# Performance work log

Hardware: AMD Instinct MI355X
Metric: run time of the kernel (lower is better)

## Reference

```python
"""Hybrid diffusion / flow-matching backbone step: parallel head groups per layer
(GQA attention with qk-RMSNorm and 2-D axial rotary | short gated conv | multi-scale
pooling), each branch SiLU-gated (Mamba-block style), one combined input projection,
one output projection, adaLN shift/scale/gate modulation, context as an un-noised prefix.

Inputs:
  x_prompt (BATCH, SEQ, D_MODEL)            context tokens of new requests (group i)
  x_sample (DEC_BATCH, DEC_SEQ, D_MODEL)    noisy latent grid tokens (group ii)
  cache_k  (DEC_BATCH, DEPTH, PAST_LEN, N_KV_HEADS, HEAD_DIM)  cached context keys (qk-normed, no rotary)
  cache_v  (DEC_BATCH, DEPTH, PAST_LEN, N_KV_HEADS, HEAD_DIM)  cached context values
  c        (DEC_BATCH, D_MODEL)             conditioning vector of latent requests
  c_ctx    (D_MODEL,)                       learned constant conditioning of context tokens
  weights (stacked over DEPTH)
Output tuple:
  (y_prompt (BATCH, SEQ, D_MODEL),
   y_sample (DEC_BATCH, DEC_SEQ, D_MODEL),
   new_k    (BATCH, DEPTH, SEQ, N_KV_HEADS, HEAD_DIM),
   new_v    (BATCH, DEPTH, SEQ, N_KV_HEADS, HEAD_DIM))
"""
import jax, jax.numpy as jnp
from jax import lax
import numpy as np

D_MODEL = 1024
BATCH = 16
SEQ = 256
DEPTH = 2
DEC_BATCH = 4
DEC_SEQ = 2048
PAST_LEN = 256

GRID_W = 64
N_HEADS = 8
N_KV_HEADS = 2
HEAD_DIM = D_MODEL // 16
ATTN_W = N_HEADS * HEAD_DIM
KV_W = N_KV_HEADS * HEAD_DIM
CONV_W = D_MODEL // 4
POOL_W = D_MODEL // 4
POOL_WINDOWS = (2, 4, 8, 16)
POOL_GROUP = POOL_W // len(POOL_WINDOWS)
MIX_W = ATTN_W + CONV_W + POOL_W
SPLIT_SIZES = (ATTN_W, KV_W, KV_W, ATTN_W, CONV_W, CONV_W, CONV_W, CONV_W, POOL_W, POOL_W)
IN_W = sum(SPLIT_SIZES)
SPLIT_IDX = [int(i) for i in np.cumsum(SPLIT_SIZES)[:-1]]
CONV_K = 3
ROPE_THETA = 10000.0
Q_BLOCK = 128
EPS = 1e-6


def _rmsnorm(x, g):
    xf = x.astype(jnp.float32)
    y = xf * lax.rsqrt(jnp.mean(xf * xf, axis=-1, keepdims=True) + EPS)
    return (y * g.astype(jnp.float32)).astype(x.dtype)


def _rope_angles(n):
    rows = n // GRID_W
    row = jnp.repeat(jnp.arange(rows), GRID_W).astype(jnp.float32)
    col = jnp.tile(jnp.arange(GRID_W), rows).astype(jnp.float32)
    half = HEAD_DIM // 2
    inv = 1.0 / (ROPE_THETA ** (jnp.arange(0, half, 2, dtype=jnp.float32) / half))
    return row[:, None] * inv, col[:, None] * inv


def _rot(x, ang):
    xf = x.astype(jnp.float32)
    x1, x2 = jnp.split(xf, 2, axis=-1)
    cs = jnp.cos(ang)[None, :, None, :]
    sn = jnp.sin(ang)[None, :, None, :]
    return jnp.concatenate([x1 * cs - x2 * sn, x2 * cs + x1 * sn], axis=-1).astype(x.dtype)


def _apply_rope(x, angs):
    half = HEAD_DIM // 2
    return jnp.concatenate([_rot(x[..., :half], angs[0]), _rot(x[..., half:], angs[1])], axis=-1)


def _attend(q, k, v):
    B, S, H, D = q.shape
    KV = k.shape[2]
    G = H // KV
    nb = S // Q_BLOCK
    qb = q.reshape(B, nb, Q_BLOCK, KV, G, D).transpose(1, 0, 2, 3, 4, 5)
    scale = HEAD_DIM ** -0.5

    def one(qblk):
        s = jnp.einsum('bqkgd,btkd->bkgqt', qblk, k).astype(jnp.float32) * scale
        p = jax.nn.softmax(s, axis=-1)
        return jnp.einsum('bkgqt,btkd->bqkgd', p.astype(v.dtype), v)

    o = lax.map(one, qb)
    return o.transpose(1, 0, 2, 3, 4, 5).reshape(B, S, H * D)


def _short_conv(x, w, b):
    n = x.shape[1]
    xp = jnp.pad(x, ((0, 0), (1, 1), (0, 0)))
    return xp[:, 0:n] * w[0] + xp[:, 1:n + 1] * w[1] + xp[:, 2:n + 2] * w[2] + b


def _pool_mix(u, w_pool, scale):
    n = u.shape[1]
    uf = u.astype(jnp.float32)
    cs = jnp.concatenate([jnp.zeros_like(uf[:, :1]), jnp.cumsum(uf, axis=1)], axis=1)
    t = jnp.arange(n)
    outs = []
    for gi, win in enumerate(POOL_WINDOWS):
        sl = slice(gi * POOL_GROUP, (gi + 1) * POOL_GROUP)
        lo = jnp.clip(t - win // 2, 0, n - 1)
        hi = jnp.clip(t - win // 2 + win - 1, 0, n - 1)
        cnt = (hi - lo + 1).astype(jnp.float32)
        d = (cs[:, hi + 1, sl] - cs[:, lo, sl]) / cnt[None, :, None] - uf[:, :, sl]
        outs.append(jnp.einsum('bnc,cd->bnd', d.astype(u.dtype), w_pool[gi]))
    return jnp.concatenate(outs, axis=-1) * scale


def _layer(x, mod, norm_g, w_in, q_g, k_g, conv_w, conv_b, pool_w, pool_scale, w_out,
           angs, ctx_k, ctx_v):
    B, n, _ = x.shape
    shift, scl, gate = jnp.split(mod, 3, axis=-1)
    xn = _rmsnorm(x, norm_g) * (1 + scl) + shift
    proj = xn @ w_in
    q, k, v, z_a, h_c, b_c, c_c, z_c, u_p, z_p = jnp.split(proj, SPLIT_IDX, axis=-1)
    q = _rmsnorm(q.reshape(B, n, N_HEADS, HEAD_DIM), q_g)
    k = _rmsnorm(k.reshape(B, n, N_KV_HEADS, HEAD_DIM), k_g)
    v = v.reshape(B, n, N_KV_HEADS, HEAD_DIM)
    if angs is None:
        k_all, v_all = k, v
    else:
        q = _apply_rope(q, angs)
        k_all = jnp.concatenate([_apply_rope(k, angs), ctx_k], axis=1)
        v_all = jnp.concatenate([v, ctx_v], axis=1)
    attn = _attend(q, k_all, v_all) * jax.nn.silu(z_a)
    conv = b_c * _short_conv(c_c * h_c, conv_w, conv_b) * jax.nn.silu(z_c)
    pool = _pool_mix(u_p, pool_w, pool_scale) * jax.nn.silu(z_p)
    out = jnp.concatenate([attn, conv, pool], axis=-1) @ w_out
    return x + gate * out, k, v


def setup_inputs(seed: int = 0) -> dict:
    key = jax.random.key(seed)
    ks = jax.random.split(key, 20)
    f32 = jnp.float32
    nrm = lambda k, shape, s: jax.random.normal(k, shape, f32) * s
    return {
        "x_prompt": nrm(ks[0], (BATCH, SEQ, D_MODEL), 1.0),
        "x_sample": nrm(ks[1], (DEC_BATCH, DEC_SEQ, D_MODEL), 1.0),
        "cache_k": nrm(ks[2], (DEC_BATCH, DEPTH, PAST_LEN, N_KV_HEADS, HEAD_DIM), 1.0),
        "cache_v": nrm(ks[3], (DEC_BATCH, DEPTH, PAST_LEN, N_KV_HEADS, HEAD_DIM), 1.0),
        "c": nrm(ks[4], (DEC_BATCH, D_MODEL), 1.0),
        "c_ctx": nrm(ks[5], (D_MODEL,), 1.0),
        "norm_g": 1.0 + nrm(ks[6], (DEPTH, D_MODEL), 0.05),
        "w_ada": nrm(ks[7], (DEPTH, D_MODEL, 3 * D_MODEL), 0.5 * D_MODEL ** -0.5),
        "b_ada": nrm(ks[8], (DEPTH, 3 * D_MODEL), 0.02),
        "w_in": nrm(ks[9], (DEPTH, D_MODEL, IN_W), D_MODEL ** -0.5),
        "q_norm_g": 1.0 + nrm(ks[10], (DEPTH, HEAD_DIM), 0.05),
        "k_norm_g": 1.0 + nrm(ks[11], (DEPTH, HEAD_DIM), 0.05),
        "conv_w": nrm(ks[12], (DEPTH, CONV_K, CONV_W), CONV_K ** -0.5),
        "conv_b": nrm(ks[13], (DEPTH, CONV_W), 0.02),
        "pool_w": nrm(ks[14], (DEPTH, len(POOL_WINDOWS), POOL_GROUP, POOL_GROUP), POOL_GROUP ** -0.5),
        "pool_scale": 1.0 + nrm(ks[15], (DEPTH, POOL_W), 0.1),
        "w_out": nrm(ks[16], (DEPTH, MIX_W, D_MODEL), MIX_W ** -0.5),
        "final_g": 1.0 + nrm(ks[17], (D_MODEL,), 0.05),
    }


def reference(x_prompt, x_sample, cache_k, cache_v, c, c_ctx, norm_g, w_ada, b_ada, w_in,
              q_norm_g, k_norm_g, conv_w, conv_b, pool_w, pool_scale, w_out, final_g):
    h = x_prompt
    new_ks, new_vs = [], []
    for l in range(DEPTH):
        mod = (jax.nn.silu(c_ctx) @ w_ada[l] + b_ada[l])[None, None, :]
        h, k_l, v_l = _layer(h, mod, norm_g[l], w_in[l], q_norm_g[l], k_norm_g[l], conv_w[l],
                             conv_b[l], pool_w[l], pool_scale[l], w_out[l], None, None, None)
        new_ks.append(k_l)
        new_vs.append(v_l)
    y_prompt = _rmsnorm(h, final_g)
    new_k = jnp.stack(new_ks, axis=1)
    new_v = jnp.stack(new_vs, axis=1)

    angs = _rope_angles(x_sample.shape[1])
    z = x_sample
    for l in range(DEPTH):
        mod = (jax.nn.silu(c) @ w_ada[l] + b_ada[l])[:, None, :]
        z, _, _ = _layer(z, mod, norm_g[l], w_in[l], q_norm_g[l], k_norm_g[l], conv_w[l],
                         conv_b[l], pool_w[l], pool_scale[l], w_out[l], angs,
                         cache_k[:, l], cache_v[:, l])
    y_sample = _rmsnorm(z, final_g)
    return (y_prompt, y_sample, new_k, new_v)
```

## Files before the change

kernel.hip:

```cpp
#include <hip/hip_runtime.h>
#include <hip/hip_cooperative_groups.h>
#include <cstdint>
#include <cstdio>
namespace cg = cooperative_groups;

#define LAS __attribute__((address_space(3)))
typedef unsigned short bf16_t;
typedef short bf16x8 __attribute__((ext_vector_type(8)));
typedef short s16x4 __attribute__((ext_vector_type(4)));
typedef float f32x4 __attribute__((ext_vector_type(4)));
typedef float f32x16 __attribute__((ext_vector_type(16)));
typedef unsigned u32x4 __attribute__((ext_vector_type(4)));
typedef unsigned u32x2 __attribute__((ext_vector_type(2)));

constexpr int NTOK = 12288, NCTX = 4096, DM = 1024, INW = 2816;
constexpr size_t OUT_NK = 12582912, OUT_NV = 13631488;
constexpr float EPSF = 1e-6f;
constexpr float QSCALE = 0.125f * 1.4426950408889634f;

struct Params {
    const float *x_prompt, *x_sample, *cache_k, *cache_v, *c, *c_ctx, *norm_g, *w_ada, *b_ada, *w_in, *q_g, *k_g, *conv_w, *conv_b,
        *pool_w, *pool_scale, *w_out, *final_g;
    float* out;
    unsigned* bar;
    float* modv;
    float* rope;
    bf16_t* WinT;
    bf16_t* WoutT;
    bf16_t* PoolT;
    bf16_t* kc;
    bf16_t* vc;
    float* h;
    bf16_t* xn;
    bf16_t* proj;
    bf16_t* mix;
    int use_cg;
    int pad;
};

__device__ __forceinline__ unsigned pk_bf16(float lo, float hi) {
    unsigned r;
    asm("v_cvt_pk_bf16_f32 %0, %1, %2" : "=v"(r) : "v"(lo), "v"(hi));
    return r;
}
__device__ __forceinline__ float bf_lo(unsigned u) { return __uint_as_float(u << 16); }
__device__ __forceinline__ float bf_hi(unsigned u) { return __uint_as_float(u & 0xffff0000u); }
__device__ __forceinline__ float silu_f(float z) { return z / (1.0f + __expf(-z)); }
__device__ __forceinline__ float max3_f(float a, float b, float c) { float r; asm("v_max3_f32 %0, %1, %2, %3" : "=v"(r) : "v"(a), "v"(b), "v"(c)); return r; }
__device__ __forceinline__ int otid() { int t = threadIdx.x; asm volatile("" : "+v"(t)); return t; }

#define XB_TMO 128
#define XB_XCNT(j) (256 + 64 * (j))
#define XB_XSUB(j) (1280 + 64 * (j))
#define XB_XGEN(j) (2304 + 64 * (j))
#define XB_TOP 3328
#define XB_TOPGEN 3392
#define XCD_BAR_WORDS 3456
#define XB_SPIN_CAP (1u << 20)

__device__ __forceinline__ unsigned xb_ld(unsigned* p) { return __hip_atomic_load(p, __ATOMIC_RELAXED, __HIP_MEMORY_SCOPE_AGENT); }
__device__ __forceinline__ unsigned xb_add(unsigned* p, unsigned v) { return __hip_atomic_fetch_add(p, v, __ATOMIC_RELAXED, __HIP_MEMORY_SCOPE_AGENT); }
__device__ __forceinline__ unsigned xb_xcc_id() { return (unsigned)__builtin_amdgcn_s_getreg((3 << 11) | 20) & 0xFu; }
#define XB_SPIN(cond, bar)                                                   \
    do {                                                                     \
        unsigned _sp = 0;                                                    \
        while (cond) {                                                       \
            __builtin_amdgcn_s_sleep(1);                                     \
            if ((++_sp & 255u) == 0u) {                                      \
                if (xb_ld(&(bar)[XB_TMO])) break;                            \
                if (_sp > XB_SPIN_CAP) { atomicAdd(&(bar)[XB_TMO], 1u); break; } \
            }                                                                \
        }                                                                    \
    } while (0)

struct XcdBarrier {
    unsigned* bar;
    unsigned x;
    volatile LAS unsigned* st;
};

__device__ __forceinline__ XcdBarrier xcd_barrier_post(unsigned* bar, volatile LAS unsigned* st) {
    XcdBarrier b;
    b.bar = bar;
    b.x = xb_xcc_id();
    b.st = st;
    if (threadIdx.x == 0) (void)xb_add(&bar[XB_XCNT(b.x)], 1u);
    return b;
}
__device__ __forceinline__ void xcd_barrier_complete(unsigned* bar, unsigned x, unsigned& nloc, unsigned& nx) {
    const unsigned G = gridDim.x * gridDim.y * gridDim.z;
    unsigned sum, cnt, mine, sp = 0u;
    for (;;) {
        sum = 0u; cnt = 0u; mine = 0u;
#pragma unroll
        for (unsigned j = 0; j < 16; ++j) {
            const unsigned c = xb_ld(&bar[XB_XCNT(j)]);
            sum += c; cnt += (c > 0u) ? 1u : 0u; mine = (j == x) ? c : mine;
        }
        if (sum == G) break;
        __builtin_amdgcn_s_sleep(1);
// ... 99 lines not shown
}

__device__ __forceinline__ void phase_prep(const Params& p, unsigned char* smem) {
    for (int it = (int)gridDim.x - 1 - (int)blockIdx.x; it < 192; it += gridDim.x) prep_mod_item(p, it, smem);
    const int NTI = 2 * 11 * 16, NTO = 2 * 4 * 16;
    for (int it = blockIdx.x; it < NTI + NTO; it += gridDim.x) {
        if (it < NTI) {
            const int l = it / 176, r = it % 176, kt = r / 11, nt = r % 11;
            prep_transpose_item(p.w_in + (size_t)l * 1024 * INW, p.WinT + (size_t)l * INW * 1024, INW, kt * 64, nt * 256);
        } else {
            const int t = it - NTI, l = t / 64, r = t % 64, kt = r / 4, nt = r % 4;
            prep_transpose_item(p.w_out + (size_t)l * 1024 * 1024, p.WoutT + (size_t)l * 1024 * 1024, 1024, kt * 64, nt * 256);
        }
    }
    const int gsz = gridDim.x * 256;
    for (int i = blockIdx.x * 256 + otid(); i < 131072; i += gsz) {
        const int which = i >> 16, j4 = (i & 65535) * 4;
        const int d = j4 & 63, t = (j4 >> 6) & 255, kvh = (j4 >> 14) & 1, bl = j4 >> 15;
        const size_t si = ((size_t)(bl * 256 + t) * 2 + kvh) * 64 + d;
        const f32x4 v = *(const f32x4*)((which ? p.cache_v : p.cache_k) + si);
        u32x2 w;
        w.x = pk_bf16(v[0], v[1]);
        w.y = pk_bf16(v[2], v[3]);
        *(u32x2*)((which ? p.vc : p.kc) + j4) = w;
    }
    for (int j = blockIdx.x * 256 + otid(); j < 32768; j += gsz) {
        const int cc = j & 63, d = (j >> 6) & 63, lg = j >> 12;
        const float v = p.pool_w[((size_t)lg * 64 + cc) * 64 + d];
        p.PoolT[j] = (bf16_t)(pk_bf16(v, 0.f) & 0xffffu);
    }
    for (int j = blockIdx.x * 256 + otid(); j < 1024; j += gsz) {
        const int a = j & 15, r = j >> 4;
        const float inv = 1.0f / powf(10000.0f, (float)(2 * a) / 32.0f);
        const float ang = (float)r * inv;
        const float kf = rintf(ang * 0.15915494309189535f);
        float rr = fmaf(-kf, 6.2831854820251465f, ang);
        rr = fmaf(-kf, -1.7484555e-7f, rr);
        p.rope[j] = cosf(rr);
        p.rope[1024 + j] = sinf(rr);
    }
}

__device__ __forceinline__ float wave_sum(float v) {
#pragma unroll
    for (int o = 32; o >= 1; o >>= 1) v += __shfl_xor(v, o);
    return v;
}

__device__ __forceinline__ void phase_xn(const Params& p, int layer) {
    const int tid = otid(), lane = tid & 63, wave = tid >> 6;
    const int nw = gridDim.x * 4, w = blockIdx.x * 4 + wave;
    for (int t0 = w * 6; t0 < NTOK; t0 += nw * 6) {
        f32x4 x[6][4];
#pragma unroll
        for (int u = 0; u < 6; ++u) {
            const int tok = t0 + u;
            const float* src = layer == 0 ? (tok < NCTX ? p.x_prompt + (size_t)tok * DM : p.x_sample + (size_t)(tok - NCTX) * DM) : p.h + (size_t)tok * DM;
#pragma unroll
            for (int i = 0; i < 4; ++i) x[u][i] = *(const f32x4*)(src + i * 256 + lane * 4);
        }
#pragma unroll
        for (int u = 0; u < 6; ++u) {
            const int tok = t0 + u;
            const int v = tok < NCTX ? 0 : 1 + ((tok - NCTX) >> 11);
            const float* mv = p.modv + (size_t)(layer * 5 + v) * 3072;
            float ss = 0.f;
#pragma unroll
            for (int i = 0; i < 4; ++i) ss += x[u][i][0] * x[u][i][0] + x[u][i][1] * x[u][i][1] + x[u][i][2] * x[u][i][2] + x[u][i][3] * x[u][i][3];
            ss = wave_sum(ss);
            const float rstd = rsqrtf(ss * (1.0f / 1024.0f) + EPSF);
#pragma unroll
            for (int i = 0; i < 4; ++i) {
                const int k = i * 256 + lane * 4;
                const f32x4 g = *(const f32x4*)(p.norm_g + layer * 1024 + k);
                const f32x4 sh = *(const f32x4*)(mv + k);
                const f32x4 sc = *(const f32x4*)(mv + 1024 + k);
                float o[4];
#pragma unroll
                for (int e = 0; e < 4; ++e) o[e] = x[u][i][e] * rstd * g[e] * (1.0f + sc[e]) + sh[e];
                u32x2 wv;
                wv.x = pk_bf16(o[0], o[1]);
                wv.y = pk_bf16(o[2], o[3]);
                *(u32x2*)(p.xn + (size_t)tok * DM + k) = wv;
            }
        }
    }
}

__device__ __forceinline__ void phase_final(const Params& p) {
    const int tid = otid(), lane = tid & 63, wave = tid >> 6;
    const int nw = gridDim.x * 4, w = blockIdx.x * 4 + wave;
    f32x4 g[4];
#pragma unroll
    for (int i = 0; i < 4; ++i) g[i] = *(const f32x4*)(p.final_g + i * 256 + lane * 4);
    for (int t0 = w * 6; t0 < NTOK; t0 += nw * 6) {
        f32x4 x[6][4];
#pragma unroll
        for (int u = 0; u < 6; ++u)
#pragma unroll
            for (int i = 0; i < 4; ++i) x[u][i] = *(const f32x4*)(p.out + (size_t)(t0 + u) * DM + i * 256 + lane * 4);
#pragma unroll
        for (int u = 0; u < 6; ++u) {
            float* row = p.out + (size_t)(t0 + u) * DM;
            float ss = 0.f;
#pragma unroll
            for (int i = 0; i < 4; ++i) ss += x[u][i][0] * x[u][i][0] + x[u][i][1] * x[u][i][1] + x[u][i][2] * x[u][i][2] + x[u][i][3] * x[u][i][3];
            ss = wave_sum(ss);
            const float rstd = rsqrtf(ss * (1.0f / 1024.0f) + EPSF);
#pragma unroll
            for (int i = 0; i < 4; ++i) *(f32x4*)(row + i * 256 + lane * 4) = x[u][i] * rstd * g[i];
        }
    }
// ... 33 lines not shown
                    const int pos = (tok - NCTX) & 2047, prow = pos >> 6, pcol = pos & 63;
                    const f32x4 cr = *(const f32x4*)(p.rope + prow * 16 + fq * 4), sr = *(const f32x4*)(p.rope + 1024 + prow * 16 + fq * 4);
                    const f32x4 cc = *(const f32x4*)(p.rope + pcol * 16 + fq * 4), sn = *(const f32x4*)(p.rope + 1024 + pcol * 16 + fq * 4);
                    const f32x4 a0 = val[0], a1 = val[1], a2 = val[2], a3 = val[3];
                    val[0] = a0 * cr - a1 * sr;
                    val[1] = a1 * cr + a0 * sr;
                    val[2] = a2 * cc - a3 * sn;
                    val[3] = a3 * cc + a2 * sn;
                }
                if (isq) {
#pragma unroll
                    for (int ni = 0; ni < 4; ++ni) val[ni] = val[ni] * QSCALE;
                }
                bf16_t* pr = p.proj + (size_t)tok * INW + nw + fq * 4;
#pragma unroll
                for (int ni = 0; ni < 4; ++ni) {
                    u32x2 w;
                    w.x = pk_bf16(val[ni][0], val[ni][1]);
                    w.y = pk_bf16(val[ni][2], val[ni][3]);
                    if (STG) *(u32x2*)(ct + (tok - m0t) * 272 + (nw - n0t + fq * 4 + ni * 16) * 2) = w;
                    else *(u32x2*)(pr + ni * 16) = w;
                }
            }
        } else {
            const bool isv = nw < 768;
#pragma unroll
            for (int mi = 0; mi < MI; ++mi) {
                const int tok = mw + mi * 16 + fr;
                bf16_t* pr = p.proj + (size_t)tok * INW + nw + fq * 4;
#pragma unroll
                for (int ni = 0; ni < 4; ++ni) {
                    u32x2 w;
                    w.x = pk_bf16(acc[mi][ni][0], acc[mi][ni][1]);
                    w.y = pk_bf16(acc[mi][ni][2], acc[mi][ni][3]);
                    if (STG) *(u32x2*)(ct + (tok - m0t) * 272 + (nw - n0t + fq * 4 + ni * 16) * 2) = w;
                    else *(u32x2*)(pr + ni * 16) = w;
                }
                if (isv && ctx) {
                    float* nv = p.out + OUT_NV + ((size_t)((tok >> 8) * 2 + layer) * 256 + (tok & 255)) * 128 + (nw - 640) + fq * 4;
#pragma unroll
                    for (int ni = 0; ni < 4; ++ni) *(f32x4*)(nv + ni * 16) = acc[mi][ni];
                }
            }
        }
    } else {
        const int v = mw < NCTX ? 0 : 1 + ((mw - NCTX) >> 11);
        const float* gate = p.modv + (size_t)(layer * 5 + v) * 3072 + 2048 + nw + fq * 4;
        f32x4 gt[4];
#pragma unroll
        for (int ni = 0; ni < 4; ++ni) gt[ni] = *(const f32x4*)(gate + ni * 16);
#pragma unroll
        for (int mi = 0; mi < MI; ++mi) {
            const int tok = mw + mi * 16 + fr;
            const float* ho = (layer == 0 ? (tok < NCTX ? p.x_prompt + (size_t)tok * DM : p.x_sample + (size_t)(tok - NCTX) * DM) : p.h + (size_t)tok * DM) + nw + fq * 4;
            float* hn = (layer == 0 ? p.h : p.out) + (size_t)tok * DM + nw + fq * 4;
#pragma unroll
            for (int ni = 0; ni < 4; ++ni) {
                const f32x4 o = *(const f32x4*)(ho + ni * 16);
                *(f32x4*)(hn + ni * 16) = o + gt[ni] * acc[mi][ni];
            }
        }
    }
}

template <int MODE>
__device__ __forceinline__ void gemm_tile(const Params& p, int layer, int mt, int nt, unsigned char* smem) {
    const int tid = otid(), lane = tid & 63, wave = tid >> 6, wm = wave >> 1, wn = wave & 1;
    const int fr = lane & 15, fq = lane >> 4;
    const int m0 = mt * 128, n0 = nt * 128;
    const bf16_t* A = (MODE == 0 ? p.xn : p.mix) + (size_t)m0 * 1024;
    const bf16_t* B = (MODE == 0 ? p.WinT + (size_t)layer * INW * 1024 : p.WoutT + (size_t)layer * 1024 * 1024) + (size_t)n0 * 1024;
    f32x4 acc[4][4];
#pragma unroll
    for (int i = 0; i < 4; ++i)
#pragma unroll
        for (int j = 0; j < 4; ++j) acc[i][j] = (f32x4){0.f, 0.f, 0.f, 0.f};

    const int srow = tid >> 3, scc = tid & 7;
    const bf16_t* ag = A + (size_t)srow * 1024 + scc * 8;
    const bf16_t* bg = B + (size_t)srow * 1024 + scc * 8;
    const int wofs = srow * 128 + ((scc ^ (srow & 7)) * 16);
    u32x4 raA[4], rbA[4], raB[4], rbB[4];
    auto gload = [&](int kt, u32x4* ra, u32x4* rb) {
#pragma unroll
        for (int i = 0; i < 4; ++i) {
            ra[i] = *(const u32x4*)(ag + (size_t)i * 32 * 1024 + kt * 64);
            rb[i] = *(const u32x4*)(bg + (size_t)i * 32 * 1024 + kt * 64);
        }
    };
    auto swrite = [&](int buf, const u32x4* ra, const u32x4* rb) {
        unsigned char* Aw = smem + buf * 32768;
#pragma unroll
        for (int i = 0; i < 4; ++i) {
            *(u32x4*)(Aw + wofs + i * 4096) = ra[i];
            *(u32x4*)(Aw + 16384 + wofs + i * 4096) = rb[i];
        }
    };
    gload(0, raA, rbA);
    gload(1, raB, rbB);
    swrite(0, raA, rbA);
    __syncthreads();
    const int aro = (wm * 64 + fr) * 128, bro = (wn * 64 + fr) * 128, sw = fr & 7;
    auto step = [&](int kt, u32x4* la, u32x4* lb, const u32x4* wa, const u32x4* wb) {
        const unsigned char* As = smem + (kt & 1) * 32768;
        const unsigned char* Bs = As + 16384;
        bf16x8 af[2][4], bf[2][4];
#pragma unroll
        for (int kk = 0; kk < 2; ++kk) {
            const int co = ((kk * 4 + fq) ^ sw) * 16;
#pragma unroll
            for (int i = 0; i < 4; ++i) {
                af[kk][i] = *(const bf16x8*)(As + aro + i * 2048 + co);
// ... 130 lines not shown
#define FRAG_RD(dst, addr, OFF) asm volatile("ds_read_b128 %0, %1 offset:" #OFF : "=&v"(dst) : "v"(addr))
        FRAG_RD(bf[0], sbb, 0); FRAG_RD(bf[1], sbb, 1024); FRAG_RD(bf[2], sbb, 2048); FRAG_RD(bf[3], sbb, 3072);
        FRAG_RD(af[0], sa, 0); FRAG_RD(af[1], sa, 1024); FRAG_RD(af[2], sa, 2048); FRAG_RD(af[3], sa, 3072);
        FRAG_RD(af[4], sa, 4096); FRAG_RD(af[5], sa, 5120); FRAG_RD(af[6], sa, 6144); FRAG_RD(af[7], sa, 7168);
#undef FRAG_RD
        __builtin_amdgcn_sched_barrier(0);
        if (kt + 2 < 32) dma(kt + 2, st2);
        __builtin_amdgcn_sched_barrier(0);
        asm volatile("s_waitcnt lgkmcnt(4)" ::: "memory");
        __builtin_amdgcn_sched_barrier(0);
#pragma unroll
        for (int mi = 0; mi < 4; ++mi)
#pragma unroll
            for (int ni = 0; ni < 4; ++ni) acc[mi][ni] = __builtin_amdgcn_mfma_f32_16x16x32_bf16(bf[ni], af[mi], acc[mi][ni], 0, 0, 0);
        __builtin_amdgcn_sched_barrier(0);
        asm volatile("s_waitcnt lgkmcnt(0)" ::: "memory");
        __builtin_amdgcn_sched_barrier(0);
#pragma unroll
        for (int mi = 4; mi < 8; ++mi)
#pragma unroll
            for (int ni = 0; ni < 4; ++ni) acc[mi][ni] = __builtin_amdgcn_mfma_f32_16x16x32_bf16(bf[ni], af[mi], acc[mi][ni], 0, 0, 0);
        __builtin_amdgcn_sched_barrier(0);
        if (kt + 2 < 32) asm volatile("s_waitcnt vmcnt(6)" ::: "memory");
        else asm volatile("s_waitcnt vmcnt(0)" ::: "memory");
        __builtin_amdgcn_s_barrier();
        st = st == 2 ? 0 : st + 1;
        st2 = st2 == 2 ? 0 : st2 + 1;
    }
    if (MODE == 0) {
        gemm_epilogue<0, 8, 1>(p, layer, m0 + wm * 128, n0 + wn * 64, acc, fr, fq, smem, m0, n0);
        __syncthreads();
        u32x4 cv[16];
#pragma unroll
        for (int i = 0; i < 16; ++i) { const int e = tid + 256 * i; cv[i] = *(const u32x4*)(smem + (e >> 4) * 272 + (e & 15) * 16); }
#pragma unroll
        for (int i = 0; i < 16; ++i) { const int e = tid + 256 * i; *(u32x4*)(p.proj + (size_t)(m0 + (e >> 4)) * INW + n0 + (e & 15) * 8) = cv[i]; }
        __syncthreads();
    } else {
#pragma unroll 1
        for (int pass = 0; pass < 2; ++pass) {
            if (wm == pass) {
#pragma unroll
                for (int mi = 0; mi < 8; ++mi)
#pragma unroll
                    for (int ni = 0; ni < 4; ++ni) *(f32x4*)(smem + (mi * 16 + fr) * 528 + (wn * 64 + ni * 16 + fq * 4) * 4) = acc[mi][ni];
            }
            __syncthreads();
            const int rbase = m0 + pass * 128;
            const int c4 = (tid & 31) * 4;
            f32x4 ho[16];
#pragma unroll
            for (int i = 0; i < 16; ++i) {
                const int tok = rbase + (tid >> 5) + 8 * i;
                const float* hp = (layer == 0 ? (tok < NCTX ? p.x_prompt + (size_t)tok * DM : p.x_sample + (size_t)(tok - NCTX) * DM) : p.h + (size_t)tok * DM) + n0 + c4;
                ho[i] = *(const f32x4*)hp;
            }
            const int v = rbase < NCTX ? 0 : 1 + ((rbase - NCTX) >> 11);
            const f32x4 gt = *(const f32x4*)(p.modv + (size_t)(layer * 5 + v) * 3072 + 2048 + n0 + c4);
#pragma unroll
            for (int i = 0; i < 16; ++i) {
                const int row = (tid >> 5) + 8 * i, tok = rbase + row;
                const f32x4 a = *(const f32x4*)(smem + row * 528 + c4 * 4);
                *(f32x4*)((layer == 0 ? p.h : p.out) + (size_t)tok * DM + n0 + c4) = ho[i] + gt * a;
            }
            __syncthreads();
        }
    }
}

__device__ __forceinline__ void gemm_piece64_dma(const Params& p, int layer, int m0, int n0, unsigned char* smem) {
    const int tid = otid(), lane = tid & 63, wave = tid >> 6, wm = wave >> 1, wn = wave & 1;
    const int fr = lane & 15, fq = lane >> 4;
    const bf16_t* A = p.xn + (size_t)m0 * 1024;
    const bf16_t* B = p.WinT + (size_t)layer * INW * 1024 + (size_t)n0 * 1024;
    f32x4 acc[2][4];
#pragma unroll
    for (int i = 0; i < 2; ++i)
#pragma unroll
        for (int j = 0; j < 4; ++j) acc[i][j] = (f32x4){0.f, 0.f, 0.f, 0.f};
    const int lrow = lane >> 2, lc = (lane & 3) ^ ((4 - ((lane >> 4) & 3)) & 3);
    const bf16_t* agp = A + (size_t)(wave * 16 + lrow) * 1024 + lc * 8;
    const bf16_t* bgp = B + (size_t)(wave * 32 + lrow) * 1024 + lc * 8;
    LAS unsigned char* lbase = (LAS unsigned char*)smem;
    const int la_off = wave * 1024 + lane * 16, lb_off = 4096 + wave * 2048 + lane * 16;
    auto dma = [&](int kt, int stage) {
        LAS unsigned char* sb = lbase + stage * 12288;
        __builtin_amdgcn_global_load_lds((const void*)(agp + kt * 32), (LAS void*)(sb + la_off), 16, 0, 0);
#pragma unroll
        for (int i = 0; i < 2; ++i)
            __builtin_amdgcn_global_load_lds((const void*)(bgp + (size_t)i * 16 * 1024 + kt * 32), (LAS void*)(sb + lb_off + i * 1024), 16, 0, 0);
    };
    dma(0, 0);
    dma(1, 1);
    asm volatile("s_waitcnt vmcnt(3)" ::: "memory");
    __builtin_amdgcn_s_barrier();
    const int co = (fq ^ ((4 - ((fr >> 2) & 3)) & 3)) * 16;
    const int aro = (wm * 32 + fr) * 64 + co, bro = 4096 + (wn * 64 + fr) * 64 + co;
    int st = 0, st2 = 2;
    const unsigned lds0 = (unsigned)(uintptr_t)lbase;
#pragma unroll 1
    for (int kt = 0; kt < 32; ++kt) {
        const unsigned sa = lds0 + st * 12288 + aro, sbb = lds0 + st * 12288 + bro;
        bf16x8 af[2], bf[4];
#define FRAG_RD(dst, addr, OFF) asm volatile("ds_read_b128 %0, %1 offset:" #OFF : "=&v"(dst) : "v"(addr))
        FRAG_RD(bf[0], sbb, 0); FRAG_RD(bf[1], sbb, 1024); FRAG_RD(bf[2], sbb, 2048); FRAG_RD(bf[3], sbb, 3072);
        FRAG_RD(af[0], sa, 0); FRAG_RD(af[1], sa, 1024);
#undef FRAG_RD
        __builtin_amdgcn_sched_barrier(0);
        if (kt + 2 < 32) dma(kt + 2, st2);
        __builtin_amdgcn_sched_barrier(0);
        asm volatile("s_waitcnt lgkmcnt(0)" ::: "memory");
        __builtin_amdgcn_sched_barrier(0);
#pragma unroll
        for (int mi = 0; mi < 2; ++mi)
#pragma unroll
            for (int ni = 0; ni < 4; ++ni) acc[mi][ni] = __builtin_amdgcn_mfma_f32_16x16x32_bf16(bf[ni], af[mi], acc[mi][ni], 0, 0, 0);
// ... 57 lines not shown
    const int srow = tid >> 3, scc = tid & 7;
    const int kwo = srow * 128 + ((scc ^ ((srow >> 1) & 7)) * 16);
    const int vwo = srow * 128 + ((scc ^ (((srow >> 1) & 1) << 2)) * 16);
    u32x4 rkA[2], rvA[2], rkB[2], rvB[2];
    auto gload = [&](int j, u32x4* rk, u32x4* rv) {
        const int key0 = j * 64;
#pragma unroll
        for (int i = 0; i < 2; ++i) {
            const int row = srow + 32 * i;
            if (key0 < nself) {
                rk[i] = *(const u32x4*)(kself + (size_t)(key0 + row) * INW + scc * 8);
                rv[i] = *(const u32x4*)(vself + (size_t)(key0 + row) * INW + scc * 8);
            } else {
                rk[i] = *(const u32x4*)(kcache + (size_t)(key0 - nself + row) * 64 + scc * 8);
                rv[i] = *(const u32x4*)(vcache + (size_t)(key0 - nself + row) * 64 + scc * 8);
            }
        }
    };
    auto swrite = [&](int buf, const u32x4* rk, const u32x4* rv) {
        unsigned char* kb = smem + buf * 16384;
        unsigned char* vb = kb + 8192;
#pragma unroll
        for (int i = 0; i < 2; ++i) {
            *(u32x4*)(kb + kwo + i * 32 * 128) = rk[i];
            *(u32x4*)(vb + vwo + i * 32 * 128) = rv[i];
        }
    };
    f32x16 o[2];
#pragma unroll
    for (int i = 0; i < 16; ++i) { o[0][i] = 0.f; o[1][i] = 0.f; }
    float mrun = 0.f, mmax = -1e30f, lrun = 0.f;
    f32x16 negm, zero16;
#pragma unroll
    for (int i = 0; i < 16; ++i) { negm[i] = 0.f; zero16[i] = 0.f; }
    bool shifted = false;
    gload(0, rkA, rvA);
    swrite(0, rkA, rvA);
    if (ntiles > 1) gload(1, rkB, rvB);
    __syncthreads();
    const int kro = r31 * 128, ksw = (r31 >> 1) & 7;
    const int vq = 4 * hh + ((lane & 15) >> 2);
    const int vsw = ((vq >> 1) & 1) << 2;
    const int vcl = ((lane >> 4) & 1) * 2 + ((lane & 3) >> 1);
    const int vro0 = vq * 128 + (((0 * 4 + vcl) ^ vsw) * 16) + (lane & 1) * 8;
    const int vro1 = vq * 128 + (((1 * 4 + vcl) ^ vsw) * 16) + (lane & 1) * 8;
    auto step = [&](int j, u32x4* lk, u32x4* lv, const u32x4* wk, const u32x4* wv) {
        const unsigned char* kb = smem + (j & 1) * 16384;
        const unsigned char* vb = kb + 8192;
        bf16x8 kf[2][4];
#pragma unroll
        for (int sb = 0; sb < 2; ++sb)
#pragma unroll
            for (int ks = 0; ks < 4; ++ks) kf[sb][ks] = *(const bf16x8*)(kb + sb * 4096 + kro + (((ks * 2 + hh) ^ ksw) * 16));
        if (VAR != 1 && j + 2 < ntiles) gload(j + 2, lk, lv);
        __builtin_amdgcn_sched_barrier(0);
        f32x16 s[2];
#pragma unroll
        for (int ks = 0; ks < 4; ++ks)
#pragma unroll
            for (int sb = 0; sb < 2; ++sb) {
                if (ks == 0) {
                    if (shifted) s[sb] = __builtin_amdgcn_mfma_f32_32x32x16_bf16(kf[sb][ks], qf[ks], negm, 0, 0, 0);
                    else s[sb] = __builtin_amdgcn_mfma_f32_32x32x16_bf16(kf[sb][ks], qf[ks], zero16, 0, 0, 0);
                } else s[sb] = __builtin_amdgcn_mfma_f32_32x32x16_bf16(kf[sb][ks], qf[ks], s[sb], 0, 0, 0);
            }
        __builtin_amdgcn_sched_barrier(0);
        bf16x8 vf[2][2][2];
#pragma unroll
        for (int sb = 0; sb < 2; ++sb)
#pragma unroll
            for (int s2 = 0; s2 < 2; ++s2)
#pragma unroll
                for (int dt = 0; dt < 2; ++dt) {
                    const LAS unsigned char* va = (const LAS unsigned char*)(vb) + (sb * 32 + s2 * 16) * 128 + (dt ? vro1 : vro0);
                    const s16x4 a0 = __builtin_amdgcn_ds_read_tr16_b64_v4i16((LAS s16x4*)(va));
                    const s16x4 a1 = __builtin_amdgcn_ds_read_tr16_b64_v4i16((LAS s16x4*)(va + 8 * 128));
                    vf[sb][s2][dt] = (bf16x8){a0[0], a0[1], a0[2], a0[3], a1[0], a1[1], a1[2], a1[3]};
                }
        __builtin_amdgcn_sched_barrier(0);
        float mloc = max3_f(s[0][0], s[1][0], s[0][1]);
        mloc = max3_f(mloc, s[1][1], s[0][2]);
#pragma unroll
        for (int i = 2; i < 16; ++i) mloc = max3_f(mloc, s[1][i], s[0][(i + 1) & 15]);
        float lsum = 0.f;
#pragma unroll
        for (int sb = 0; sb < 2; ++sb)
#pragma unroll
            for (int i = 0; i < 16; ++i) { if (VAR != 2) { s[sb][i] = __builtin_amdgcn_exp2f(s[sb][i]); lsum += s[sb][i]; } }
        lrun += lsum;
        bf16x8 pf[2][2];
#pragma unroll
        for (int sb = 0; sb < 2; ++sb)
#pragma unroll
            for (int s2 = 0; s2 < 2; ++s2) {
                u32x4 pw;
                pw.x = pk_bf16(s[sb][s2 * 8 + 0], s[sb][s2 * 8 + 1]);
                pw.y = pk_bf16(s[sb][s2 * 8 + 2], s[sb][s2 * 8 + 3]);
                pw.z = pk_bf16(s[sb][s2 * 8 + 4], s[sb][s2 * 8 + 5]);
                pw.w = pk_bf16(s[sb][s2 * 8 + 6], s[sb][s2 * 8 + 7]);
                pf[sb][s2] = __builtin_bit_cast(bf16x8, pw);
            }
        __builtin_amdgcn_sched_barrier(0);
#pragma unroll
        for (int sb = 0; sb < 2; ++sb)
#pragma unroll
            for (int s2 = 0; s2 < 2; ++s2)
#pragma unroll
                for (int dt = 0; dt < 2; ++dt) o[dt] = __builtin_amdgcn_mfma_f32_32x32x16_bf16(vf[sb][s2][dt], pf[sb][s2], o[dt], 0, 0, 0);
        __builtin_amdgcn_sched_barrier(0);
        mloc = fmaxf(mloc, __shfl_xor(mloc, 32));
        mmax = fmaxf(mmax, mrun + mloc);
        if (__builtin_expect(__any(fabsf(mmax - mrun) > 40.0f), 0)) {
            asm volatile("" ::: "memory");
            const float alpha = __builtin_amdgcn_exp2f(mrun - mmax);
            mrun = mmax;
            lrun *= alpha;
            shifted = true;
#pragma unroll
            for (int i = 0; i < 16; ++i) { o[0][i] *= alpha; o[1][i] *= alpha; negm[i] = -mrun; }
        }
        if (VAR != 1 && j + 1 < ntiles) swrite((j + 1) & 1, wk, wv);
        __syncthreads();
    };
    for (int j = 0; j < ntiles; j += 2) {
        step(j, rkA, rvA, rkB, rvB);
        step(j + 1, rkB, rvB, rkA, rvA);
    }
    const float ltot = lrun + __shfl_xor(lrun, 32);
    const float inv = 1.0f / ltot;
    const bf16_t* zp = p.proj + (size_t)qtok * INW + 768 + head * 64;
    bf16_t* mp = (VAR == 0 ? p.mix : p.xn) + (size_t)qtok * DM + head * 64;
#pragma unroll
    for (int dt = 0; dt < 2; ++dt)
#pragma unroll
        for (int rq = 0; rq < 4; ++rq) {
            const int d0 = dt * 32 + 8 * rq + 4 * hh;
            const u32x2 zz = *(const u32x2*)(zp + d0);
            const float z0 = bf_lo(zz.x), z1 = bf_hi(zz.x), z2 = bf_lo(zz.y), z3 = bf_hi(zz.y);
            u32x2 w;
            w.x = pk_bf16(o[dt][rq * 4 + 0] * inv * silu_f(z0), o[dt][rq * 4 + 1] * inv * silu_f(z1));
            w.y = pk_bf16(o[dt][rq * 4 + 2] * inv * silu_f(z2), o[dt][rq * 4 + 3] * inv * silu_f(z3));
            *(u32x2*)(mp + d0) = w;
        }
}

__device__ __forceinline__ void unpack8(const u32x4 u, float* f) {
    f[0] = bf_lo(u.x); f[1] = bf_hi(u.x); f[2] = bf_lo(u.y); f[3] = bf_hi(u.y);
    f[4] = bf_lo(u.z); f[5] = bf_hi(u.z); f[6] = bf_lo(u.w); f[7] = bf_hi(u.w);
}

template <int WIN>
__device__ __forceinline__ void pool_group(const Params& p, int layer, int T0, int toff, int seqlen, int gi, int fr, int fq, const bf16x8 (&wf)[4][2],
                                           const f32x4 (&ps)[4], const unsigned char* smem) {
    constexpr int HALF = WIN / 2;
    u32x2 zz[2][4];
#pragma unroll
    for (int mi = 0; mi < 2; ++mi)
#pragma unroll
        for (int ni = 0; ni < 4; ++ni) zz[mi][ni] = *(const u32x2*)(p.proj + (size_t)(T0 + mi * 16 + fr) * INW + 2560 + gi * 64 + ni * 16 + fq * 4);
#pragma unroll
    for (int mi = 0; mi < 2; ++mi) {
// ... 167 lines not shown
    __shared__ __attribute__((aligned(16))) unsigned char smem[73728];
    __shared__ uint4 xbw;
    if (p.use_cg) cg::this_grid().sync();
    if (threadIdx.x == 0) xbw = make_uint4(0u, 0u, 0u, 0u);
    __syncthreads();
    XcdBarrier xb = xcd_barrier_post(p.bar, (volatile LAS unsigned*)&xbw);
    for (int ph = lo; ph < hi; ++ph) {
        if (ph > lo) xcd_barrier(xb);
        if (ph == 0) phase_prep(p, smem);
        else if (ph == 9) phase_final(p);
        else {
            const int layer = (ph - 1) >> 2, ty = (ph - 1) & 3;
            if (ty == 0) phase_xn(p, layer);
            else if (ty == 1) phase_gemm<0>(p, layer, smem);
            else if (ty == 2) phase_mixer(p, layer, smem);
            else phase_gemm<1>(p, layer, smem);
        }
    }
}

#ifndef MK_MULTI
#define MK_MULTI 0
#endif

extern "C" void kernel_launch(void* const* d_in, const int* in_sizes, int n_in, void* d_out, int out_size, void* d_ws, size_t ws_size,
                              hipStream_t stream) {
    static int grid_blocks = 0;
    if (!grid_blocks) {
        int dev = 0, cus = 0, per_cu = 0;
        hipGetDevice(&dev);
        hipDeviceGetAttribute(&cus, hipDeviceAttributeMultiprocessorCount, dev);
        hipOccupancyMaxActiveBlocksPerMultiprocessor(&per_cu, mega, 256, 0);
        if (per_cu > 2) per_cu = 2;
        if (per_cu < 1) per_cu = 1;
        grid_blocks = cus * per_cu;
    }
    Params p{};
    const float* const* in = (const float* const*)d_in;
    p.x_prompt = in[0]; p.x_sample = in[1]; p.cache_k = in[2]; p.cache_v = in[3]; p.c = in[4]; p.c_ctx = in[5]; p.norm_g = in[6];
    p.w_ada = in[7]; p.b_ada = in[8]; p.w_in = in[9]; p.q_g = in[10]; p.k_g = in[11]; p.conv_w = in[12]; p.conv_b = in[13];
    p.pool_w = in[14]; p.pool_scale = in[15]; p.w_out = in[16]; p.final_g = in[17];
    p.out = (float*)d_out;
    unsigned char* ws = (unsigned char*)d_ws;
    size_t off = 0;
    auto take = [&](size_t bytes) { unsigned char* r = ws + off; off += (bytes + 255) & ~(size_t)255; return r; };
    p.bar = (unsigned*)take(XCD_BAR_WORDS * 4);
    p.modv = (float*)take(2 * 5 * 3072 * 4);
    p.rope = (float*)take(2048 * 4);
    p.WinT = (bf16_t*)take((size_t)2 * INW * 1024 * 2);
    p.WoutT = (bf16_t*)take((size_t)2 * 1024 * 1024 * 2);
    p.PoolT = (bf16_t*)take(2 * 4 * 64 * 64 * 2);
    p.kc = (bf16_t*)take(262144 * 2);
    p.vc = (bf16_t*)take(262144 * 2);
    p.h = (float*)take((size_t)NTOK * DM * 4);
    p.xn = (bf16_t*)take((size_t)NTOK * DM * 2);
    p.proj = (bf16_t*)take((size_t)NTOK * INW * 2);
    p.mix = (bf16_t*)take((size_t)NTOK * DM * 2);
    p.use_cg = 0;
    p.pad = 0;
    hipMemsetAsync(p.bar, 0, XCD_BAR_WORDS * 4, stream);
#if MK_MULTI
    for (int ph = 0; ph < 10; ++ph) {
        int lo = ph, hi = ph + 1;
        void* args[] = {&p, &lo, &hi};
        hipError_t e = hipLaunchCooperativeKernel((void*)mega, dim3(grid_blocks), dim3(256), args, 0, stream);
        if (e != hipSuccess) fprintf(stderr, "launch failed: %s\n", hipGetErrorString(e));
    }
#else
    int lo = 0, hi = 10;
    void* args[] = {&p, &lo, &hi};
    hipError_t e = hipLaunchCooperativeKernel((void*)mega, dim3(grid_blocks), dim3(256), args, 0, stream);
    if (e != hipSuccess) fprintf(stderr, "cooperative launch failed: %s (grid %d)\n", hipGetErrorString(e), grid_blocks);
#endif
}
```

Measured before the change: 580.6 us.

## Store inter-layer residual in bf16 and restructure attention softmax per sub-block

The residual stream h between layer 0 and layer 1 is now stored as bf16 instead of fp32. This halves its write and read traffic in the output-projection epilogues and in the layer-1 norm phase. The attention inner loop is also reordered: V fragments are read from LDS and the next global load is issued before the QK MFMAs, and max, exp, pack and PV MFMAs now run per 32-key sub-block so matrix and vector work can interleave. The bf16 residual loses precision in the skip connection, which may affect accuracy.

```diff
diff --git a/kernel.hip b/kernel.hip
--- a/kernel.hip
+++ b/kernel.hip
@@ -30,7 +30,7 @@
     bf16_t* PoolT;
     bf16_t* kc;
     bf16_t* vc;
-    float* h;
+    bf16_t* h;
     bf16_t* xn;
     bf16_t* proj;
     bf16_t* mix;
@@ -46,6 +46,7 @@
 __device__ __forceinline__ float bf_lo(unsigned u) { return __uint_as_float(u << 16); }
 __device__ __forceinline__ float bf_hi(unsigned u) { return __uint_as_float(u & 0xffff0000u); }
 __device__ __forceinline__ float silu_f(float z) { return z / (1.0f + __expf(-z)); }
+__device__ __forceinline__ f32x4 bf4_to_f32(const u32x2 u) { return (f32x4){bf_lo(u.x), bf_hi(u.x), bf_lo(u.y), bf_hi(u.y)}; }
 __device__ __forceinline__ float max3_f(float a, float b, float c) { float r; asm("v_max3_f32 %0, %1, %2, %3" : "=v"(r) : "v"(a), "v"(b), "v"(c)); return r; }
 __device__ __forceinline__ int otid() { int t = threadIdx.x; asm volatile("" : "+v"(t)); return t; }
 
@@ -251,12 +252,24 @@
     const int nw = gridDim.x * 4, w = blockIdx.x * 4 + wave;
     for (int t0 = w * 6; t0 < NTOK; t0 += nw * 6) {
         f32x4 x[6][4];
-#pragma unroll
-        for (int u = 0; u < 6; ++u) {
-            const int tok = t0 + u;
-            const float* src = layer == 0 ? (tok < NCTX ? p.x_prompt + (size_t)tok * DM : p.x_sample + (size_t)(tok - NCTX) * DM) : p.h + (size_t)tok * DM;
-#pragma unroll
-            for (int i = 0; i < 4; ++i) x[u][i] = *(const f32x4*)(src + i * 256 + lane * 4);
+        if (layer == 0) {
+#pragma unroll
+            for (int u = 0; u < 6; ++u) {
+                const int tok = t0 + u;
+                const float* src = tok < NCTX ? p.x_prompt + (size_t)tok * DM : p.x_sample + (size_t)(tok - NCTX) * DM;
+#pragma unroll
+                for (int i = 0; i < 4; ++i) x[u][i] = *(const f32x4*)(src + i * 256 + lane * 4);
+            }
+        } else {
+            u32x2 r[6][4];
+#pragma unroll
+            for (int u = 0; u < 6; ++u)
+#pragma unroll
+                for (int i = 0; i < 4; ++i) r[u][i] = *(const u32x2*)(p.h + (size_t)(t0 + u) * DM + i * 256 + lane * 4);
+#pragma unroll
+            for (int u = 0; u < 6; ++u)
+#pragma unroll
+                for (int i = 0; i < 4; ++i) x[u][i] = bf4_to_f32(r[u][i]);
         }
 #pragma unroll
         for (int u = 0; u < 6; ++u) {
@@ -396,12 +409,20 @@
 #pragma unroll
         for (int mi = 0; mi < MI; ++mi) {
             const int tok = mw + mi * 16 + fr;
-            const float* ho = (layer == 0 ? (tok < NCTX ? p.x_prompt + (size_t)tok * DM : p.x_sample + (size_t)(tok - NCTX) * DM) : p.h + (size_t)tok * DM) + nw + fq * 4;
-            float* hn = (layer == 0 ? p.h : p.out) + (size_t)tok * DM + nw + fq * 4;
+            const size_t eo = (size_t)tok * DM + nw + fq * 4;
+            const float* xin = (tok < NCTX ? p.x_prompt + (size_t)tok * DM : p.x_sample + (size_t)(tok - NCTX) * DM) + nw + fq * 4;
 #pragma unroll
             for (int ni = 0; ni < 4; ++ni) {
-                const f32x4 o = *(const f32x4*)(ho + ni * 16);
-                *(f32x4*)(hn + ni * 16) = o + gt[ni] * acc[mi][ni];
+                if (layer == 0) {
+                    const f32x4 r = *(const f32x4*)(xin + ni * 16) + gt[ni] * acc[mi][ni];
+                    u32x2 w;
+                    w.x = pk_bf16(r[0], r[1]);
+                    w.y = pk_bf16(r[2], r[3]);
+                    *(u32x2*)(p.h + eo + ni * 16) = w;
+                } else {
+                    const f32x4 o = bf4_to_f32(*(const u32x2*)(p.h + eo + ni * 16));
+                    *(f32x4*)(p.out + eo + ni * 16) = o + gt[ni] * acc[mi][ni];
+                }
             }
         }
     }
@@ -638,8 +659,8 @@
 #pragma unroll
             for (int i = 0; i < 16; ++i) {
                 const int tok = rbase + (tid >> 5) + 8 * i;
-                const float* hp = (layer == 0 ? (tok < NCTX ? p.x_prompt + (size_t)tok * DM : p.x_sample + (size_t)(tok - NCTX) * DM) : p.h + (size_t)tok * DM) + n0 + c4;
-                ho[i] = *(const f32x4*)hp;
+                if (layer == 0) ho[i] = *(const f32x4*)((tok < NCTX ? p.x_prompt + (size_t)tok * DM : p.x_sample + (size_t)(tok - NCTX) * DM) + n0 + c4);
+                else ho[i] = bf4_to_f32(*(const u32x2*)(p.h + (size_t)tok * DM + n0 + c4));
             }
             const int v = rbase < NCTX ? 0 : 1 + ((rbase - NCTX) >> 11);
             const f32x4 gt = *(const f32x4*)(p.modv + (size_t)(layer * 5 + v) * 3072 + 2048 + n0 + c4);
@@ -647,7 +668,15 @@
             for (int i = 0; i < 16; ++i) {
                 const int row = (tid >> 5) + 8 * i, tok = rbase + row;
                 const f32x4 a = *(const f32x4*)(smem + row * 528 + c4 * 4);
-                *(f32x4*)((layer == 0 ? p.h : p.out) + (size_t)tok * DM + n0 + c4) = ho[i] + gt * a;
+                const f32x4 r = ho[i] + gt * a;
+                if (layer == 0) {
+                    u32x2 w;
+                    w.x = pk_bf16(r[0], r[1]);
+                    w.y = pk_bf16(r[2], r[3]);
+                    *(u32x2*)(p.h + (size_t)tok * DM + n0 + c4) = w;
+                } else {
+                    *(f32x4*)(p.out + (size_t)tok * DM + n0 + c4) = r;
+                }
             }
             __syncthreads();
         }
@@ -811,19 +840,6 @@
         for (int sb = 0; sb < 2; ++sb)
 #pragma unroll
             for (int ks = 0; ks < 4; ++ks) kf[sb][ks] = *(const bf16x8*)(kb + sb * 4096 + kro + (((ks * 2 + hh) ^ ksw) * 16));
-        if (VAR != 1 && j + 2 < ntiles) gload(j + 2, lk, lv);
-        __builtin_amdgcn_sched_barrier(0);
-        f32x16 s[2];
-#pragma unroll
-        for (int ks = 0; ks < 4; ++ks)
-#pragma unroll
-            for (int sb = 0; sb < 2; ++sb) {
-                if (ks == 0) {
-                    if (shifted) s[sb] = __builtin_amdgcn_mfma_f32_32x32x16_bf16(kf[sb][ks], qf[ks], negm, 0, 0, 0);
-                    else s[sb] = __builtin_amdgcn_mfma_f32_32x32x16_bf16(kf[sb][ks], qf[ks], zero16, 0, 0, 0);
-                } else s[sb] = __builtin_amdgcn_mfma_f32_32x32x16_bf16(kf[sb][ks], qf[ks], s[sb], 0, 0, 0);
-            }
-        __builtin_amdgcn_sched_barrier(0);
         bf16x8 vf[2][2][2];
 #pragma unroll
         for (int sb = 0; sb < 2; ++sb)
@@ -836,20 +852,29 @@
                     const s16x4 a1 = __builtin_amdgcn_ds_read_tr16_b64_v4i16((LAS s16x4*)(va + 8 * 128));
                     vf[sb][s2][dt] = (bf16x8){a0[0], a0[1], a0[2], a0[3], a1[0], a1[1], a1[2], a1[3]};
                 }
-        __builtin_amdgcn_sched_barrier(0);
-        float mloc = max3_f(s[0][0], s[1][0], s[0][1]);
-        mloc = max3_f(mloc, s[1][1], s[0][2]);
-#pragma unroll
-        for (int i = 2; i < 16; ++i) mloc = max3_f(mloc, s[1][i], s[0][(i + 1) & 15]);
-        float lsum = 0.f;
+        if (VAR != 1 && j + 2 < ntiles) gload(j + 2, lk, lv);
+        __builtin_amdgcn_sched_barrier(0);
+        f32x16 s[2];
+        float mloc, lsum = 0.f;
+        bf16x8 pf[2][2];
 #pragma unroll
         for (int sb = 0; sb < 2; ++sb)
 #pragma unroll
+            for (int ks = 0; ks < 4; ++ks) {
+                if (ks == 0) {
+                    if (shifted) s[sb] = __builtin_amdgcn_mfma_f32_32x32x16_bf16(kf[sb][ks], qf[ks], negm, 0, 0, 0);
+                    else s[sb] = __builtin_amdgcn_mfma_f32_32x32x16_bf16(kf[sb][ks], qf[ks], zero16, 0, 0, 0);
+                } else s[sb] = __builtin_amdgcn_mfma_f32_32x32x16_bf16(kf[sb][ks], qf[ks], s[sb], 0, 0, 0);
+            }
+#pragma unroll
+        for (int sb = 0; sb < 2; ++sb) {
+            float m0 = max3_f(s[sb][0], s[sb][1], s[sb][2]);
+#pragma unroll
+            for (int i = 3; i < 15; i += 2) m0 = max3_f(m0, s[sb][i], s[sb][i + 1]);
+            m0 = fmaxf(m0, s[sb][15]);
+            mloc = sb == 0 ? m0 : fmaxf(mloc, m0);
+#pragma unroll
             for (int i = 0; i < 16; ++i) { if (VAR != 2) { s[sb][i] = __builtin_amdgcn_exp2f(s[sb][i]); lsum += s[sb][i]; } }
-        lrun += lsum;
-        bf16x8 pf[2][2];
-#pragma unroll
-        for (int sb = 0; sb < 2; ++sb)
 #pragma unroll
             for (int s2 = 0; s2 < 2; ++s2) {
                 u32x4 pw;
@@ -859,13 +884,12 @@
                 pw.w = pk_bf16(s[sb][s2 * 8 + 6], s[sb][s2 * 8 + 7]);
                 pf[sb][s2] = __builtin_bit_cast(bf16x8, pw);
             }
-        __builtin_amdgcn_sched_barrier(0);
-#pragma unroll
-        for (int sb = 0; sb < 2; ++sb)
 #pragma unroll
             for (int s2 = 0; s2 < 2; ++s2)
 #pragma unroll
                 for (int dt = 0; dt < 2; ++dt) o[dt] = __builtin_amdgcn_mfma_f32_32x32x16_bf16(vf[sb][s2][dt], pf[sb][s2], o[dt], 0, 0, 0);
+        }
+        lrun += lsum;
         __builtin_amdgcn_sched_barrier(0);
         mloc = fmaxf(mloc, __shfl_xor(mloc, 32));
         mmax = fmaxf(mmax, mrun + mloc);
@@ -1139,7 +1163,7 @@
     p.PoolT = (bf16_t*)take(2 * 4 * 64 * 64 * 2);
     p.kc = (bf16_t*)take(262144 * 2);
     p.vc = (bf16_t*)take(262144 * 2);
-    p.h = (float*)take((size_t)NTOK * DM * 4);
+    p.h = (bf16_t*)take((size_t)NTOK * DM * 2);
     p.xn = (bf16_t*)take((size_t)NTOK * DM * 2);
     p.proj = (bf16_t*)take((size_t)NTOK * INW * 2);
     p.mix = (bf16_t*)take((size_t)NTOK * DM * 2);
```

After: 564.2 us. 2.8% less time.
